# Kernel tuning notes

Hardware: AMD Instinct MI355X
Metric: run time of the kernel (lower is better)

The kernel has to match this reference:

```python
"""Bidirectional hybrid encoder trunk: 4 layers of parallel head groups (Hymba-style).

Each layer:
  h = RMSNorm(x)
  p = h @ W_in   (one combined projection; columns partitioned among the head groups)
  group A (gMLP chunked spatial gating, 4 heads x 128 ch): u, v = gelu(p_A);
      out_A = u * (W_s[head] @ LayerNorm(v) + b[head]) within 128-position chunks (full, unmasked W_s)
  group B (GLA, 4 heads, d_k=64, d_v=128): chunked gated linear attention with a low-rank
      data-dependent diagonal decay, one scan forward (diagonal included) and one backward
      (diagonal excluded) with separate decay parameters, summed; per-head RMSNorm, swish output gate
  x = x + concat(out_A, out_B) @ W_out
  h = RMSNorm(x); z = dwconv3_centred(h @ W_up); x = x + (silu(z_gate) * z_val) @ W_down
Final RMSNorm.
Input x: (BATCH, SEQ, D_MODEL) float32. Output: (BATCH, SEQ, D_MODEL).
"""
import jax, jax.numpy as jnp
from jax import lax

D_MODEL = 1024
BATCH = 2
SEQ = 8192
DEPTH = 4

D_MIX = D_MODEL
A_WIDTH = D_MIX // 2
B_WIDTH = D_MIX - A_WIDTH
A_HEADS = 4
A_HEAD_DIM = A_WIDTH // A_HEADS
CHUNK = 128
B_HEADS = 4
B_VAL_DIM = B_WIDTH // B_HEADS
B_KEY_DIM = B_VAL_DIM // 2
QK_WIDTH = B_HEADS * B_KEY_DIM
GATE_RANK = 16
GATE_NORMALIZER = 16.0
N_IN = 2 * A_WIDTH + 2 * QK_WIDTH + 2 * B_WIDTH + 2 * GATE_RANK
D_FF = 2816
CONV_WIDTH = 3
EPS = 1e-6


def _split_points():
    sizes = [A_WIDTH, A_WIDTH, QK_WIDTH, QK_WIDTH, B_WIDTH, B_WIDTH, GATE_RANK, GATE_RANK]
    pts, acc = [], 0
    for s in sizes[:-1]:
        acc += s
        pts.append(acc)
    return pts


def _rmsnorm(x, g):
    xf = x.astype(jnp.float32)
    y = xf * lax.rsqrt(jnp.mean(xf * xf, axis=-1, keepdims=True) + EPS)
    return (y * g.astype(jnp.float32)).astype(x.dtype)


def _layernorm(x, g, b):
    xf = x.astype(jnp.float32)
    mu = jnp.mean(xf, axis=-1, keepdims=True)
    var = jnp.mean(jnp.square(xf - mu), axis=-1, keepdims=True)
    y = (xf - mu) * lax.rsqrt(var + EPS)
    return (y * g.astype(jnp.float32) + b.astype(jnp.float32)).astype(x.dtype)


def _spatial_gating(u, v, w_s, b_s, ln_g, ln_b):
    bsz, s = u.shape[0], u.shape[1]
    n = s // CHUNK
    vn = _layernorm(v, ln_g, ln_b).reshape(bsz, n, CHUNK, A_HEADS, A_HEAD_DIM)
    mixed = jnp.einsum('hij,bnjhd->bnihd', w_s, vn) + b_s.T[None, None, :, :, None]
    return u * mixed.reshape(bsz, s, A_HEADS, A_HEAD_DIM)


def _gla_chunked(q, k, v, log_a, include_diag):
    bsz, s, h, dk = q.shape
    dv = v.shape[-1]
    n = s // CHUNK
    f32 = jnp.float32
    qc = q.astype(f32).reshape(bsz, n, CHUNK, h, dk)
    kc = k.astype(f32).reshape(bsz, n, CHUNK, h, dk)
    vc = v.astype(f32).reshape(bsz, n, CHUNK, h, dv)
    cum = jnp.cumsum(log_a.astype(f32).reshape(bsz, n, CHUNK, h, dk), axis=2)
    cum_last = cum[:, :, -1:]
    q_dec = qc * jnp.exp(cum)
    k_inv = kc * jnp.exp(-cum)
    k_to_end = kc * jnp.exp(cum_last - cum)
    scores = jnp.einsum('bnihd,bnjhd->bnhij', q_dec, k_inv)
    mask = jnp.tril(jnp.ones((CHUNK, CHUNK), dtype=bool), k=0 if include_diag else -1)
    scores = jnp.where(mask, scores, 0.0)
    o_intra = jnp.einsum('bnhij,bnjhe->bnihe', scores, vc)
    d_state = jnp.einsum('bnjhd,bnjhe->bnhde', k_to_end, vc)
    chunk_decay = jnp.exp(cum_last[:, :, 0])

    def step(state, inp):
        ds, dec = inp
        return state * dec[..., None] + ds, state

    s0 = jnp.zeros((bsz, h, dk, dv), f32)
    _, states = lax.scan(step, s0, (jnp.swapaxes(d_state, 0, 1), jnp.swapaxes(chunk_decay, 0, 1)))
    states = jnp.swapaxes(states, 0, 1)
    o_inter = jnp.einsum('bnihd,bnhde->bnihe', q_dec, states)
    return (o_intra + o_inter).reshape(bsz, s, h, dv)


def _dwconv_centred(z, w, b):
    s = z.shape[1]
    half = CONV_WIDTH // 2
    zp = jnp.pad(z, ((0, 0), (half, half), (0, 0)))
    out = b
    for t in range(CONV_WIDTH):
        out = out + zp[:, t:t + s] * w[t]
    return out


def setup_inputs(seed: int = 0) -> dict:
    key = jax.random.key(seed)
    ks = jax.random.split(key, 20)
    f32 = jnp.float32
    nrm = lambda k, shape, scale: jax.random.normal(k, shape, f32) * scale
    return {
        "x": nrm(ks[0], (BATCH, SEQ, D_MODEL), 1.0),
        "g_mix": 1.0 + nrm(ks[1], (DEPTH, D_MODEL), 0.02),
        "w_in": nrm(ks[2], (DEPTH, D_MODEL, N_IN), D_MODEL ** -0.5),
        "w_s": nrm(ks[3], (DEPTH, A_HEADS, CHUNK, CHUNK), CHUNK ** -0.5),
        "b_s": 1.0 + nrm(ks[4], (DEPTH, A_HEADS, CHUNK), 0.1),
        "ln_g": 1.0 + nrm(ks[5], (DEPTH, A_HEADS, A_HEAD_DIM), 0.02),
        "ln_b": nrm(ks[6], (DEPTH, A_HEADS, A_HEAD_DIM), 0.02),
        "w_gate_f": nrm(ks[7], (DEPTH, GATE_RANK, QK_WIDTH), GATE_RANK ** -0.5),
        "b_gate_f": nrm(ks[8], (DEPTH, QK_WIDTH), 0.1),
        "w_gate_b": nrm(ks[9], (DEPTH, GATE_RANK, QK_WIDTH), GATE_RANK ** -0.5),
        "b_gate_b": nrm(ks[10], (DEPTH, QK_WIDTH), 0.1),
        "g_gla": 1.0 + nrm(ks[11], (DEPTH, B_HEADS, B_VAL_DIM), 0.02),
        "w_out": nrm(ks[12], (DEPTH, D_MIX, D_MODEL), D_MIX ** -0.5),
        "g_ffn": 1.0 + nrm(ks[13], (DEPTH, D_MODEL), 0.02),
        "w_up": nrm(ks[14], (DEPTH, D_MODEL, 2 * D_FF), D_MODEL ** -0.5),
        "conv_w": nrm(ks[15], (DEPTH, CONV_WIDTH, 2 * D_FF), CONV_WIDTH ** -0.5),
        "conv_b": nrm(ks[16], (DEPTH, 2 * D_FF), 0.02),
        "w_down": nrm(ks[17], (DEPTH, D_FF, D_MODEL), D_FF ** -0.5),
        "g_final": 1.0 + nrm(ks[18], (D_MODEL,), 0.02),
    }


def reference(x, g_mix, w_in, w_s, b_s, ln_g, ln_b, w_gate_f, b_gate_f, w_gate_b, b_gate_b,
              g_gla, w_out, g_ffn, w_up, conv_w, conv_b, w_down, g_final):
    bsz, s, _ = x.shape
    pts = _split_points()
    q_scale = B_KEY_DIM ** -0.5
    for l in range(DEPTH):
        h = _rmsnorm(x, g_mix[l])
        p = h @ w_in[l]
        pa_u, pa_v, pq, pk, pv, pg, r_f, r_b = jnp.split(p, pts, axis=-1)
        u = jax.nn.gelu(pa_u, approximate=False).reshape(bsz, s, A_HEADS, A_HEAD_DIM)
        va = jax.nn.gelu(pa_v, approximate=False).reshape(bsz, s, A_HEADS, A_HEAD_DIM)
        out_a = _spatial_gating(u, va, w_s[l], b_s[l], ln_g[l], ln_b[l])
        q = pq.reshape(bsz, s, B_HEADS, B_KEY_DIM) * q_scale
        k = pk.reshape(bsz, s, B_HEADS, B_KEY_DIM)
        vb = pv.reshape(bsz, s, B_HEADS, B_VAL_DIM)
        la_f = (jax.nn.log_sigmoid((r_f @ w_gate_f[l] + b_gate_f[l]).astype(jnp.float32))
                / GATE_NORMALIZER).reshape(bsz, s, B_HEADS, B_KEY_DIM)
        la_b = (jax.nn.log_sigmoid((r_b @ w_gate_b[l] + b_gate_b[l]).astype(jnp.float32))
                / GATE_NORMALIZER).reshape(bsz, s, B_HEADS, B_KEY_DIM)
        o_fwd = _gla_chunked(q, k, vb, la_f, True)
        o_bwd = jnp.flip(_gla_chunked(jnp.flip(q, 1), jnp.flip(k, 1), jnp.flip(vb, 1),
                                      jnp.flip(la_b, 1), False), 1)
        o = (o_fwd + o_bwd).astype(x.dtype)
        out_b = _rmsnorm(o, g_gla[l]) * jax.nn.silu(pg.reshape(bsz, s, B_HEADS, B_VAL_DIM))
        mixed = jnp.concatenate([out_a.reshape(bsz, s, A_WIDTH),
                                 out_b.reshape(bsz, s, B_WIDTH)], axis=-1)
        x = x + mixed @ w_out[l]
        h = _rmsnorm(x, g_ffn[l])
        z = _dwconv_centred(h @ w_up[l], conv_w[l], conv_b[l])
        z_gate, z_val = jnp.split(z, [D_FF], axis=-1)
        x = x + (jax.nn.silu(z_gate) * z_val) @ w_down[l]
    return _rmsnorm(x, g_final)
```

## Files before the change

kernel.hip:

```cpp
#include <hip/hip_runtime.h>
#include <hip/hip_cooperative_groups.h>
#include <cstdio>
#include <cstdint>
namespace pg8 {
#define PG8_LAS __attribute__((address_space(3)))
typedef unsigned short bf16_t;
typedef short bf16x8 __attribute__((ext_vector_type(8)));
typedef float f32x4 __attribute__((ext_vector_type(4)));
typedef unsigned u32x4 __attribute__((ext_vector_type(4)));
constexpr int BM = 256, BK = 64, HALF = 128, HTB = HALF * BK * 2  , STAGE_BYTES = 8 * HTB, NXCD = 8, WGM = 8;

__host__ __device__ __forceinline__ int lds_byte(int r, int c) { const int st = (r >> 4) * 2 + (c >> 5), rr = r & 15, cc = c & 31, ob = rr * 64 + cc * 2; return st * 1024 + (ob ^ (((ob >> 9) & 1) << 5)); }
__host__ __device__ __forceinline__ void stage_rc(int b, int& R, int& C) { const int st = b / 1024, sb = b % 1024, swz = sb ^ (((sb >> 9) & 1) << 5); R = (st >> 1) * 16 + swz / 64; C = (st & 1) * 32 + (swz % 64) / 2; }
__host__ __device__ __forceinline__ int perm32(int rho) { const int n = rho >> 4, i = rho & 15; return 8 * (i >> 2) + 4 * n + (i & 3); }

struct Unit { int pm, pn; };
struct Gemm { const bf16_t* A; const bf16_t* Bt; int M, N, K; };

struct StaticOrder {
    int nM, nN, nwg, G, c;
    __host__ __device__ void init(int M, int N, int G_, int c_) { nM = M / BM; nN = N / BM; nwg = nM * nN; G = G_; c = c_; }
    __host__ __device__ bool next(int i, Unit& u) const {
        const long L = (long)i * G + c; if (L >= nwg) return false;
        int wgid = (int)L; { const int q = nwg / NXCD, r = nwg % NXCD, xcd = wgid % NXCD, off = wgid / NXCD; wgid = (xcd < r ? xcd * (q + 1) : r * (q + 1) + (xcd - r) * q) + off; }
        const int nig = WGM * nN, gid = wgid / nig, fm = gid * WGM, gsz = (nM - fm) < WGM ? (nM - fm) : WGM;
        u.pm = fm + ((wgid % nig) % gsz); u.pn = (wgid % nig) / gsz; return true;
    }
    __device__ __forceinline__ void a_ready(const Unit&) const {}
    __device__ __forceinline__ void done(const Unit&) const {}
};

__device__ __forceinline__ unsigned cvt_pk_bf16(float lo, float hi) { unsigned r; asm volatile("v_cvt_pk_bf16_f32 %0, %1, %2" : "=v"(r) : "v"(lo), "v"(hi)); return r; }
typedef float f32x2 __attribute__((ext_vector_type(2)));
__device__ __forceinline__ f32x2 gelu_pk(f32x2 v) {
    const f32x2 av = __builtin_elementwise_abs(v), d = av * 0.2316418882f + 1.0f;
    f32x2 t; t.x = __builtin_amdgcn_rcpf(d.x); t.y = __builtin_amdgcn_rcpf(d.y);
    f32x2 q = t * 0.5307027145f + (-0.7265760135f); q = q * t + 0.7107068705f; q = q * t + (-0.142248368f); q = q * t + 0.127414796f; q = q * t;
    const f32x2 s = (v * v) * (-0.72134752044f);
    f32x2 e; e.x = __builtin_amdgcn_exp2f(s.x); e.y = __builtin_amdgcn_exp2f(s.y);
    return __builtin_elementwise_max(v, (f32x2){0.f, 0.f}) - av * (q * e);
}

template <int ACT  > struct EpiBf16 {
    static constexpr bool PERM = true, AFTER_DRAIN = false; static_assert(ACT == 0 || ACT == 1, "EpiBf16: ACT is 0 (none) or 1 (gelu_pk)");
    bf16_t* O; int ldc; const float* bias; int split_cols; size_t split_stride; float scale0;
    __device__ __forceinline__ void operator()(const f32x4 (&acc)[2][2][4][2], const Unit& u, int wr, int wc, int fr, int fq) const {
        const int row0 = u.pm * BM + wr * 64 + fr; int colt = u.pn * BM; bf16_t* base = O;
        float sc = 1.f; if (split_cols) { const int t = colt / split_cols; base += (size_t)t * split_stride; colt -= t * split_cols; if (t == 0) sc = scale0; }
        const int col0 = colt + wc * 32 + 8 * fq, bcol0 = u.pn * BM + wc * 32 + 8 * fq;
        f32x4 bv[2][2];
#pragma unroll
        for (int bj = 0; bj < 2; ++bj)
#pragma unroll
            for (int n = 0; n < 2; ++n) bv[bj][n] = bias ? *(const f32x4*)(bias + bcol0 + bj * HALF + 4 * n) : (f32x4){0.f, 0.f, 0.f, 0.f};
#pragma unroll
        for (int ai = 0; ai < 2; ++ai)
#pragma unroll
            for (int m = 0; m < 4; ++m) { bf16_t* rowp = base + (size_t)(row0 + ai * HALF + m * 16) * ldc + col0;
#pragma unroll
                for (int bj = 0; bj < 2; ++bj) { f32x4 v0 = acc[ai][bj][m][0] + bv[bj][0], v1 = acc[ai][bj][m][1] + bv[bj][1];
                    if (ACT == 1) { f32x2 a = gelu_pk((f32x2){v0[0], v0[1]}), b = gelu_pk((f32x2){v0[2], v0[3]}), c = gelu_pk((f32x2){v1[0], v1[1]}), d = gelu_pk((f32x2){v1[2], v1[3]});
                        v0 = (f32x4){a.x, a.y, b.x, b.y}; v1 = (f32x4){c.x, c.y, d.x, d.y}; }
                    v0 = v0 * sc; v1 = v1 * sc; u32x4 w; w.x = cvt_pk_bf16(v0[0], v0[1]); w.y = cvt_pk_bf16(v0[2], v0[3]); w.z = cvt_pk_bf16(v1[0], v1[1]); w.w = cvt_pk_bf16(v1[2], v1[3]);
                    *(u32x4*)(rowp + bj * HALF) = w; } }
    }
};
template <class Epi, class Sched, bool ALIGN_EPI = false, bool SP2 = false>
__device__ __forceinline__ void gemm_phase(PG8_LAS unsigned char* lds, const Gemm g, const Sched& S, const Epi& E, const int tid) {
    const int wid = __builtin_amdgcn_readfirstlane(tid >> 6), lane = tid & 63, wr = wid >> 2, wc = wid & 3, fr = lane & 15, fq = lane >> 4;
    const int K = g.K, nt = K / BK;
    unsigned voffA[2], voffB[2];
#pragma unroll
    for (int i = 0; i < 2; ++i) { int R, C; stage_rc(tid * 16 + i * 8192, R, C); const int Rb = Epi::PERM ? ((R & ~31) + perm32(R & 31)) : R;
// ... 323 lines not shown
                const float rs = row_rstd(ss, row);
#pragma unroll
                for (int bj = 0; bj < 2; ++bj) { const f32x4 v0 = acc[ai][bj][m][0] * rs, v1 = acc[ai][bj][m][1] * rs;
                    u32x4 w; w.x = pk2(v0[0], v0[1]); w.y = pk2(v0[2], v0[3]); w.z = pk2(v1[0], v1[1]); w.w = pk2(v1[2], v1[3]);
                    *(u32x4*)(rowp + bj * 128) = w; } }
    }
};
template <bool LAST>
struct EpiRes16 {
    static constexpr bool PERM = true, AFTER_DRAIN = true, APERM = false;
    bf16* xb; float* out; float* ssp; const float* gfin; unsigned* pcnt;
    __device__ __forceinline__ void fused(f32x4 (&acc)[2][2][4][2], const pg8::Unit& u, int wr, int wc, int fr, int fq, PG8_LAS unsigned char* lds, int wid, int lane) const {
        const int row0 = u.pm * 256 + wr * 64 + fr, col0 = u.pn * 256 + wc * 32 + 8 * fq;
        PG8_LAS float* part = (PG8_LAS float*)lds;
        PG8_LAS float* rtab = (PG8_LAS float*)(lds + 4096);
        u32x4 xva[2][4][2];
#pragma unroll
        for (int ai = 0; ai < 2; ++ai)
#pragma unroll
            for (int m = 0; m < 4; ++m)
#pragma unroll
                for (int bj = 0; bj < 2; ++bj) xva[ai][m][bj] = *(const u32x4*)(xb + (size_t)(row0 + ai * 128 + m * 16) * D + col0 + bj * 128);
        f32x4 gq[2][2];
        if (LAST) {
#pragma unroll
            for (int bj = 0; bj < 2; ++bj) { gq[bj][0] = *(const f32x4*)(gfin + col0 + bj * 128); gq[bj][1] = *(const f32x4*)(gfin + col0 + bj * 128 + 4); } }
#pragma unroll
        for (int ai = 0; ai < 2; ++ai)
#pragma unroll
            for (int m = 0; m < 4; ++m) { const int row = row0 + ai * 128 + m * 16; const size_t off = (size_t)row * D + col0; float sq = 0.f;
#pragma unroll
                for (int bj = 0; bj < 2; ++bj) { const u32x4 xv = xva[ai][m][bj];
                    const f32x4 x0 = (f32x4){bf_lo(xv.x), bf_hi(xv.x), bf_lo(xv.y), bf_hi(xv.y)} + acc[ai][bj][m][0], x1 = (f32x4){bf_lo(xv.z), bf_hi(xv.z), bf_lo(xv.w), bf_hi(xv.w)} + acc[ai][bj][m][1];
                    { const f32x4 s4 = x0 * x0 + x1 * x1; sq += (s4[0] + s4[1]) + (s4[2] + s4[3]); }
                    if (LAST) { acc[ai][bj][m][0] = x0; acc[ai][bj][m][1] = x1; }
                    else *(u32x4*)(xb + off + bj * 128) = (u32x4){pk2(x0[0], x0[1]), pk2(x0[2], x0[3]), pk2(x1[0], x1[1]), pk2(x1[2], x1[3])}; }
                sq += __shfl_xor(sq, 16); sq += __shfl_xor(sq, 32);
                if (fq == 0) part[(ai * 128 + wr * 64 + m * 16 + fr) * 4 + wc] = sq; }
        asm volatile("s_waitcnt lgkmcnt(0)" ::: "memory"); __builtin_amdgcn_s_barrier(); asm volatile("" ::: "memory");
        const int t = wid * 64 + lane;
        float own = 0.f;
        if (t < 256) { const f32x4 p = *(const PG8_LAS f32x4*)(part + t * 4); own = (p[0] + p[1]) + (p[2] + p[3]); }
        if (!LAST) { if (t < 256) ssp[(size_t)(u.pm * 256 + t) * 4 + u.pn] = own; }
        else {
            if (t < 256) __hip_atomic_store(ssp + (size_t)(u.pm * 256 + t) * 4 + u.pn, own, __ATOMIC_RELAXED, __HIP_MEMORY_SCOPE_AGENT);
            asm volatile("s_waitcnt vmcnt(0)" ::: "memory");
            if (wid < 4 && lane == 0) __hip_atomic_fetch_add(pcnt + 64 * u.pm, 1u, __ATOMIC_RELAXED, __HIP_MEMORY_SCOPE_AGENT);
            if (wid == 0) {
                for (unsigned sp = 0; sp < (1u << 20); ++sp) {
                    if ((unsigned)__builtin_amdgcn_readfirstlane((int)__hip_atomic_load(pcnt + 64 * u.pm, __ATOMIC_RELAXED, __HIP_MEMORY_SCOPE_AGENT)) >= 16u) break;
                    __builtin_amdgcn_s_sleep(2);
                }
                __builtin_amdgcn_fence(__ATOMIC_ACQUIRE, "agent");
            }
            asm volatile("s_waitcnt vmcnt(0) lgkmcnt(0)" ::: "memory"); __builtin_amdgcn_s_barrier(); asm volatile("" ::: "memory");
            if (t < 256) { const float* sp4 = ssp + (size_t)(u.pm * 256 + t) * 4; float q4[4];
#pragma unroll
                for (int k = 0; k < 4; ++k) q4[k] = __hip_atomic_load(sp4 + k, __ATOMIC_RELAXED, __HIP_MEMORY_SCOPE_AGENT);
                rtab[t] = rsqrtf(((q4[0] + q4[1]) + (q4[2] + q4[3])) * (1.f / D) + EPS); }
            asm volatile("s_waitcnt vmcnt(0) lgkmcnt(0)" ::: "memory"); __builtin_amdgcn_s_barrier(); asm volatile("" ::: "memory");
#pragma unroll
            for (int ai = 0; ai < 2; ++ai)
#pragma unroll
                for (int m = 0; m < 4; ++m) { const float rs = rtab[ai * 128 + wr * 64 + m * 16 + fr]; const size_t off = (size_t)(row0 + ai * 128 + m * 16) * D + col0;
#pragma unroll
                    for (int bj = 0; bj < 2; ++bj) { *(f32x4*)(out + off + bj * 128) = acc[ai][bj][m][0] * rs * gq[bj][0]; *(f32x4*)(out + off + bj * 128 + 4) = acc[ai][bj][m][1] * rs * gq[bj][1]; } }
        }
// ... 148 lines not shown
    }
}
__device__ __forceinline__ void stage_rbuf(const bf16* P, int row0, LAS unsigned char* lds, int tid) {
    const int r = tid >> 2, part = tid & 3;
    const u32x4 v = *(const u32x4*)(P + (size_t)(row0 + r) * NINP + 2560 + part * 8);
    LAS f32x4* dst = (LAS f32x4*)(lds + RBUF_OFF + (r * 32 + part * 8) * 4);
    dst[0] = (f32x4){bf_lo(v.x), bf_hi(v.x), bf_lo(v.y), bf_hi(v.y)};
    dst[1] = (f32x4){bf_lo(v.z), bf_hi(v.z), bf_lo(v.w), bf_hi(v.w)};
}
template <bool LN>
__device__ __forceinline__ void stage_T(const bf16* P, int row0, int col0, LAS unsigned char* buf, int wave, int lane, const float* lng, const float* lnb) {
    float a[16], b[16];
    const bf16* src = P + (size_t)(row0 + 16 * wave) * NINP + col0 + 2 * lane;
#pragma unroll
    for (int s = 0; s < 16; ++s) { const unsigned v = *(const unsigned*)(src + (size_t)s * NINP); a[s] = bf_lo(v); b[s] = bf_hi(v); }
    if (LN) {
        const f32x2 g = *(const f32x2*)(lng + 2 * lane), bb = *(const f32x2*)(lnb + 2 * lane);
#pragma unroll
        for (int s = 0; s < 16; ++s) {
            const float mu = wave_sum(a[s] + b[s]) * (1.f / 128.f);
            const float da = a[s] - mu, db = b[s] - mu;
            const float rstd = rsqrtf(wave_sum(da * da + db * db) * (1.f / 128.f) + EPS);
            a[s] = da * rstd * g.x + bb.x; b[s] = db * rstd * g.y + bb.y;
        }
    }
    LAS u32x4* d0 = (LAS u32x4*)(buf + ((2 * lane) * LDT + 16 * wave) * 2);
    LAS u32x4* d1 = (LAS u32x4*)(buf + ((2 * lane + 1) * LDT + 16 * wave) * 2);
    d0[0] = (u32x4){pk2(a[0], a[1]), pk2(a[2], a[3]), pk2(a[4], a[5]), pk2(a[6], a[7])};
    d0[1] = (u32x4){pk2(a[8], a[9]), pk2(a[10], a[11]), pk2(a[12], a[13]), pk2(a[14], a[15])};
    d1[0] = (u32x4){pk2(b[0], b[1]), pk2(b[2], b[3]), pk2(b[4], b[5]), pk2(b[6], b[7])};
    d1[1] = (u32x4){pk2(b[8], b[9]), pk2(b[10], b[11]), pk2(b[12], b[13]), pk2(b[14], b[15])};
}
struct CumState { float cf[2][8], cb[2][8], tf[2], tb[2]; };
__device__ __forceinline__ void gate_dir(const float* wg, const float* bgp, const LAS unsigned char* rb, float (&la)[2][8]) {
    f32x2 wv[16];
#pragma unroll
    for (int t = 0; t < 16; ++t) wv[t] = *(const f32x2*)(wg + t * 256);
    const f32x2 bv = *(const f32x2*)bgp;
#pragma unroll
    for (int s = 0; s < 8; ++s) {
        const LAS f32x4* r = (const LAS f32x4*)(rb + s * 128);
        f32x2 pp = bv;
#pragma unroll
        for (int q = 0; q < 4; ++q) { const f32x4 rv = r[q];
#pragma unroll
            for (int e = 0; e < 4; ++e) pp = __builtin_elementwise_fma((f32x2){rv[e], rv[e]}, wv[4 * q + e], pp); }
        la[0][s] = logsig_f(pp.x) * (0.0625f * 1.44269504089f); la[1][s] = logsig_f(pp.y) * (0.0625f * 1.44269504089f);
        if (s & 1) __builtin_amdgcn_sched_barrier(0);
    }
}
__device__ __forceinline__ void compute_cum(const Args& a, int l, int h, LAS unsigned char* lds, int wave, int lane, CumState& C) {
    const int p = lane & 31, seg = 2 * wave + (lane >> 5);
    const int co = l * 256 + h * 64 + 2 * p;
    const LAS unsigned char* rb = lds + RBUF_OFF + (8 * seg) * 128;
    gate_dir(a.in[7] + (size_t)l * 16 * 256 + h * 64 + 2 * p, a.in[8] + co, rb, C.cf);
    { float r0 = 0.f, r1 = 0.f;
#pragma unroll
      for (int s = 0; s < 8; ++s) { r0 += C.cf[0][s]; r1 += C.cf[1][s]; C.cf[0][s] = r0; C.cf[1][s] = r1; } }
    __builtin_amdgcn_sched_barrier(0);
    gate_dir(a.in[9] + (size_t)l * 16 * 256 + h * 64 + 2 * p, a.in[10] + co, rb + 64, C.cb);
    { float r0 = 0.f, r1 = 0.f;
#pragma unroll
      for (int s = 7; s >= 0; --s) { r0 += C.cb[0][s]; r1 += C.cb[1][s]; C.cb[0][s] = r0; C.cb[1][s] = r1; } }
    __builtin_amdgcn_sched_barrier(0);
    LAS float* tot = (LAS float*)(lds + TOT_OFF);
    *(LAS f32x2*)(tot + seg * 64 + 2 * p) = (f32x2){C.cf[0][7], C.cf[1][7]};
    *(LAS f32x2*)(tot + (16 + seg) * 64 + 2 * p) = (f32x2){C.cb[0][0], C.cb[1][0]};
    LBAR();
    float of0 = 0.f, of1 = 0.f, tf0 = 0.f, tf1 = 0.f, ob0 = 0.f, ob1 = 0.f, tb0 = 0.f, tb1 = 0.f;
#pragma unroll
    for (int sg = 0; sg < 16; ++sg) {
        const f32x2 x = *(const LAS f32x2*)(tot + sg * 64 + 2 * p), y = *(const LAS f32x2*)(tot + (16 + sg) * 64 + 2 * p);
        tf0 += x.x; tf1 += x.y; tb0 += y.x; tb1 += y.y;
        if (sg < seg) { of0 += x.x; of1 += x.y; }
        if (sg > seg) { ob0 += y.x; ob1 += y.y; }
    }
#pragma unroll
    for (int s = 0; s < 8; ++s) { C.cf[0][s] += of0; C.cf[1][s] += of1; C.cb[0][s] += ob0; C.cb[1][s] += ob1; }
    C.tf[0] = tf0; C.tf[1] = tf1; C.tb[0] = tb0; C.tb[1] = tb1;
    __builtin_amdgcn_sched_barrier(0);
}
__device__ __forceinline__ void mixer_a_item(const Args& a, int l, int item, LAS unsigned char* lds, int tid, int wave, int lane) {
    asm volatile("" : "+v"(tid)); lane = tid & 63;
    const int h = item & 3, row0 = (item >> 2) * 128;
    const bf16* P = (const bf16*)(a.ws + WS_P);
    const int p = lane & 31, seg = 2 * wave + (lane >> 5);
    LBAR();
    unsigned kraw[8];
    { const bf16* kp = P + (size_t)(row0 + 8 * seg) * NINP + 1280 + h * 64 + 2 * p;
#pragma unroll
    for (int s = 0; s < 8; ++s) kraw[s] = *(const unsigned*)(kp + (size_t)s * NINP); }
    stage_rbuf(P, row0, lds, tid);
    stage_T<false>(P, row0, 1536 + h * 128, lds + MB0, wave, lane, nullptr, nullptr);
    LBAR();
    CumState C; compute_cum(a, l, h, lds, wave, lane, C);
    { f32x4* cq = (f32x4*)(a.ws + WS_CUM) + (size_t)item * 4096 + tid;
      cq[0] = (f32x4){C.cf[0][0], C.cf[0][1], C.cf[0][2], C.cf[0][3]}; cq[512] = (f32x4){C.cf[0][4], C.cf[0][5], C.cf[0][6], C.cf[0][7]};
      cq[1024] = (f32x4){C.cf[1][0], C.cf[1][1], C.cf[1][2], C.cf[1][3]}; cq[1536] = (f32x4){C.cf[1][4], C.cf[1][5], C.cf[1][6], C.cf[1][7]};
      cq[2048] = (f32x4){C.cb[0][0], C.cb[0][1], C.cb[0][2], C.cb[0][3]}; cq[2560] = (f32x4){C.cb[0][4], C.cb[0][5], C.cb[0][6], C.cb[0][7]};
      cq[3072] = (f32x4){C.cb[1][0], C.cb[1][1], C.cb[1][2], C.cb[1][3]}; cq[3584] = (f32x4){C.cb[1][4], C.cb[1][5], C.cb[1][6], C.cb[1][7]}; }
    float k0[8], k1[8];
#pragma unroll
    for (int s = 0; s < 8; ++s) { k0[s] = bf_lo(kraw[s]); k1[s] = bf_hi(kraw[s]); }
    {
        const f32x2 tf2 = (f32x2){C.tf[0], C.tf[1]}, tb2 = (f32x2){C.tb[0], C.tb[1]};
        float ef0[8], ef1[8], eb0[8], eb1[8];
#pragma unroll
        for (int s = 0; s < 8; ++s) {
            const f32x2 k2 = (f32x2){k0[s], k1[s]};
            const f32x2 af = tf2 - (f32x2){C.cf[0][s], C.cf[1][s]}, ab = tb2 - (f32x2){C.cb[0][s], C.cb[1][s]};
            const f32x2 rf = k2 * (f32x2){__builtin_amdgcn_exp2f(af.x), __builtin_amdgcn_exp2f(af.y)}, rb2 = k2 * (f32x2){__builtin_amdgcn_exp2f(ab.x), __builtin_amdgcn_exp2f(ab.y)};
            ef0[s] = rf.x; ef1[s] = rf.y; eb0[s] = rb2.x; eb1[s] = rb2.y;
        }
        *(LAS u32x4*)(lds + MB2 + ((2 * p) * LDT + 8 * seg) * 2) = (u32x4){pk2(ef0[0], ef0[1]), pk2(ef0[2], ef0[3]), pk2(ef0[4], ef0[5]), pk2(ef0[6], ef0[7])};
        *(LAS u32x4*)(lds + MB2 + ((2 * p + 1) * LDT + 8 * seg) * 2) = (u32x4){pk2(ef1[0], ef1[1]), pk2(ef1[2], ef1[3]), pk2(ef1[4], ef1[5]), pk2(ef1[6], ef1[7])};
        *(LAS u32x4*)(lds + MB2 + ((64 + 2 * p) * LDT + 8 * seg) * 2) = (u32x4){pk2(eb0[0], eb0[1]), pk2(eb0[2], eb0[3]), pk2(eb0[4], eb0[5]), pk2(eb0[6], eb0[7])};
        *(LAS u32x4*)(lds + MB2 + ((64 + 2 * p + 1) * LDT + 8 * seg) * 2) = (u32x4){pk2(eb1[0], eb1[1]), pk2(eb1[2], eb1[3]), pk2(eb1[4], eb1[5]), pk2(eb1[6], eb1[7])};
    }
    if (seg == 0) { float* dec = (float*)(a.ws + WS_DEC) + (size_t)item * 128;
        *(f32x2*)(dec + 2 * p) = (f32x2){__builtin_amdgcn_exp2f(C.tf[0]), __builtin_amdgcn_exp2f(C.tf[1])}; *(f32x2*)(dec + 64 + 2 * p) = (f32x2){__builtin_amdgcn_exp2f(C.tb[0]), __builtin_amdgcn_exp2f(C.tb[1])}; }
    LBAR();
    const int dir = wave >> 2, r0 = 32 * (wave & 3), fr = lane & 15, fq = lane >> 4;
    float* DS = (float*)(a.ws + WS_DS) + (size_t)(item * 2 + dir) * 8192 + (r0 + 4 * fq) * 64 + fr;
#pragma unroll
    for (int n = 0; n < 4; ++n) {
        f32x4 acc[2] = {(f32x4){0.f, 0.f, 0.f, 0.f}, (f32x4){0.f, 0.f, 0.f, 0.f}};
        mma_rc<2, 4>((const LAS bf16*)(lds + MB0), LDT, r0, (const LAS bf16*)(lds + MB2) + dir * 64 * LDT, LDT, 16 * n, acc, lane);
#pragma unroll
        for (int t = 0; t < 2; ++t)
#pragma unroll
            for (int r = 0; r < 4; ++r) DS[(16 * t + r) * 64 + 16 * n] = acc[t][r];
    }
}
__device__ __forceinline__ void mixer_scan(const Args& a, int tid) {
    const float* DS = (const float*)(a.ws + WS_DS); const float* DEC = (const float*)(a.ws + WS_DEC); bf16* ST = (bf16*)(a.ws + WS_ST);
    for (int gid = blockIdx.x * NTHR + tid; gid < 16 * 8192; gid += gridDim.x * NTHR) {
        const int elem = gid & 8191, sq = gid >> 13, b = sq >> 3, h = (sq >> 1) & 3, dir = sq & 1;
        const long blk0 = (long)(((b * 64) * 4 + h) * 2 + dir) + (dir ? 63 * 8 : 0); const long bstep = dir ? -8 : 8;
        const float* dsp = DS + blk0 * 8192 + elem; const float* dcp = DEC + blk0 * 64 + (elem & 63); bf16* stp = ST + blk0 * 8192 + elem;
        float ds[64], dc[64];
#pragma unroll
        for (int s = 0; s < 64; ++s) { ds[s] = dsp[(long)s * bstep * 8192]; dc[s] = dcp[(long)s * bstep * 64]; }
        float S = 0.f;
#pragma unroll
        for (int s = 0; s < 64; ++s) { stp[(long)s * bstep * 8192] = (bf16)f2bf(S); S = S * dc[s] + ds[s]; }
    }
}
__device__ __forceinline__ void mixer_c_gla(const Args& a, int l, int item, LAS unsigned char* lds, int tid, int wave, int lane) {
    asm volatile("" : "+v"(tid)); lane = tid & 63;
    const int h = item & 3, row0 = (item >> 2) * 128;
    const bf16* P = (const bf16*)(a.ws + WS_P); bf16* MIX = (bf16*)(a.ws + WS_MIX); const bf16* ST = (const bf16*)(a.ws + WS_ST);
    __syncthreads();
    stage_rbuf(P, row0, lds, tid);
    stage_T<false>(P, row0, 1536 + h * 128, lds + MB0, wave, lane, nullptr, nullptr);
    __syncthreads();
    CumState C; compute_cum(a, l, h, lds, wave, lane, C);
    const int p = lane & 31, seg = 2 * wave + (lane >> 5);
    const bf16* prb = P + (size_t)(row0 + 8 * seg) * NINP + h * 64 + 2 * p;
    LAS unsigned char* qdb = lds + MB2 + (8 * seg * LDT + 2 * p) * 2; LAS unsigned char* kib = lds + MB3 + (8 * seg * LDK + 2 * p) * 2;
#pragma unroll
    for (int s = 0; s < 8; ++s) {
        const bf16* pr = prb + (size_t)s * NINP;
        const unsigned qv = *(const unsigned*)(pr + 1024), kv = *(const unsigned*)(pr + 1280);
        const float q0 = bf_lo(qv), q1 = bf_hi(qv), k0 = bf_lo(kv), k1 = bf_hi(kv);
        *(LAS unsigned*)(qdb + s * LDT * 2) = pk2(q0 * __expf(C.cf[0][s]), q1 * __expf(C.cf[1][s]));
        *(LAS unsigned*)(qdb + s * LDT * 2 + 128) = pk2(q0 * __expf(C.cb[0][s]), q1 * __expf(C.cb[1][s]));
        *(LAS unsigned*)(kib + s * LDK * 2) = pk2(k0 * __expf(-C.cf[0][s]), k1 * __expf(-C.cf[1][s]));
        *(LAS unsigned*)(kib + (128 + s) * LDK * 2) = pk2(k0 * __expf(-C.cb[0][s]), k1 * __expf(-C.cb[1][s]));
        if (s & 1) __builtin_amdgcn_sched_barrier(0);
    }
    __syncthreads();
    const int fr = lane & 15, fq = lane >> 4, w = wave;
#pragma unroll
    for (int t = 0; t < 8; ++t) {
        f32x4 sf[1] = {(f32x4){0.f, 0.f, 0.f, 0.f}}, sb[1] = {(f32x4){0.f, 0.f, 0.f, 0.f}};
        if (t <= w) mma_rc<1, 2>((const LAS bf16*)(lds + MB3), LDK, 16 * t, (const LAS bf16*)(lds + MB2), LDT, 16 * w, sf, lane);
        if (t >= w) mma_rc<1, 2>((const LAS bf16*)(lds + MB3) + 128 * LDK, LDK, 16 * t, (const LAS bf16*)(lds + MB2) + 64, LDT, 16 * w, sb, lane);
        const int i = 16 * w + fr, j0 = 16 * t + 4 * fq;
        float v[4];
#pragma unroll
        for (int r = 0; r < 4; ++r) v[r] = (j0 + r <= i) ? sf[0][r] : sb[0][r];
        *(LAS u32x2*)(lds + MB1 + (i * LDT + 4 * fq) * 2 + 32 * t) = (u32x2){pk2(v[0], v[1]), pk2(v[2], v[3])};
    }
    __syncthreads();
#pragma unroll
    for (int q = 0; q < 4; ++q) { const int c = tid + NTHR * q, dir = c >> 10, cc = c & 1023, e = cc >> 3, part = cc & 7;
        const u32x4 v = *(const u32x4*)(ST + (size_t)(item * 2 + dir) * 8192 + e * 64 + part * 8);
        *(LAS u32x4*)(lds + MB3 + (e * LDT + dir * 64 + part * 8) * 2) = v; }
    f32x4 acc[8];
#pragma unroll
    for (int t = 0; t < 8; ++t) acc[t] = (f32x4){0.f, 0.f, 0.f, 0.f};
    mma_rc<8, 4>((const LAS bf16*)(lds + MB0), LDT, 0, (const LAS bf16*)(lds + MB1), LDT, 16 * w, acc, lane);
    __syncthreads();
    mma_rc<8, 4>((const LAS bf16*)(lds + MB3), LDT, 0, (const LAS bf16*)(lds + MB2), LDT, 16 * w, acc, lane);
    float ss = 0.f;
#pragma unroll
    for (int t = 0; t < 8; ++t) ss += (acc[t][0] * acc[t][0] + acc[t][1] * acc[t][1]) + (acc[t][2] * acc[t][2] + acc[t][3] * acc[t][3]);
    ss += __shfl_xor(ss, 16); ss += __shfl_xor(ss, 32);
    const float rstd = rsqrtf(ss * (1.f / 128.f) + EPS);
    const int row = row0 + 16 * w + fr;
    const bf16* pg = P + (size_t)row * NINP + 2048 + h * 128 + 4 * fq; const float* gg = a.in[11] + (size_t)(l * 4 + h) * 128 + 4 * fq;
    bf16* mo = MIX + (size_t)row * D + 512 + h * 128 + 4 * fq;
#pragma unroll
    for (int t = 0; t < 8; ++t) { const u32x2 gv = *(const u32x2*)(pg + 16 * t); const f32x4 g4 = *(const f32x4*)(gg + 16 * t);
        const float o0 = acc[t][0] * rstd * g4[0] * silu_f(bf_lo(gv.x)), o1 = acc[t][1] * rstd * g4[1] * silu_f(bf_hi(gv.x));
        const float o2 = acc[t][2] * rstd * g4[2] * silu_f(bf_lo(gv.y)), o3 = acc[t][3] * rstd * g4[3] * silu_f(bf_hi(gv.y));
        *(u32x2*)(mo + 16 * t) = (u32x2){pk2(o0, o1), pk2(o2, o3)}; }
}
__device__ __forceinline__ void mixer_c_gmlp(const Args& a, int l, int item, LAS unsigned char* lds, int tid, int wave, int lane) {
    asm volatile("" : "+v"(tid)); lane = tid & 63;
    const int h = item & 3, row0 = (item >> 2) * 128;
    const bf16* P = (const bf16*)(a.ws + WS_P); bf16* MIX = (bf16*)(a.ws + WS_MIX);
    __syncthreads();
    { const float* Ws = a.in[3] + (size_t)(l * 4 + h) * 16384; const int r = tid >> 2, cp = (tid & 3) * 32;
#pragma unroll
      for (int q = 0; q < 4; ++q) { const f32x4 x0 = *(const f32x4*)(Ws + r * 128 + cp + 8 * q), x1 = *(const f32x4*)(Ws + r * 128 + cp + 8 * q + 4);
          *(LAS u32x4*)(lds + MB1 + (r * LDT + cp + 8 * q) * 2) = (u32x4){pk2(x0[0], x0[1]), pk2(x0[2], x0[3]), pk2(x1[0], x1[1]), pk2(x1[2], x1[3])}; } }
    stage_T<true>(P, row0, 512 + h * 128, lds + MB0, wave, lane, a.in[5] + (size_t)(l * 4 + h) * 128, a.in[6] + (size_t)(l * 4 + h) * 128);
    __syncthreads();
    const int fr = lane & 15, fq = lane >> 4, w = wave;
    f32x4 acc[8];
#pragma unroll
    for (int t = 0; t < 8; ++t) acc[t] = (f32x4){0.f, 0.f, 0.f, 0.f};
    mma_rc<8, 4>((const LAS bf16*)(lds + MB0), LDT, 0, (const LAS bf16*)(lds + MB1), LDT, 16 * w, acc, lane);
    const float bsv = a.in[4][(size_t)(l * 4 + h) * 128 + 16 * w + fr];
    const int row = row0 + 16 * w + fr;
    const bf16* up = P + (size_t)row * NINP + h * 128 + 4 * fq; bf16* mo = MIX + (size_t)row * D + h * 128 + 4 * fq;
#pragma unroll
    for (int t = 0; t < 8; ++t) { const u32x2 uv = *(const u32x2*)(up + 16 * t);
        const float o0 = bf_lo(uv.x) * (acc[t][0] + bsv), o1 = bf_hi(uv.x) * (acc[t][1] + bsv), o2 = bf_lo(uv.y) * (acc[t][2] + bsv), o3 = bf_hi(uv.y) * (acc[t][3] + bsv);
        *(u32x2*)(mo + 16 * t) = (u32x2){pk2(o0, o1), pk2(o2, o3)}; }
}
__device__ __forceinline__ void mixer_gla_item(const Args& a, int l, int item, LAS unsigned char* lds, int tid, int wave, int lane, const XcdBarrier& xb, const bool first) {
    asm volatile("" : "+v"(tid)); lane = tid & 63;
    const int h = item & 3, row0 = (item >> 2) * 128;
    const bf16* P = (const bf16*)(a.ws + WS_P); bf16* MIX = (bf16*)(a.ws + WS_MIX); const bf16* ST = (const bf16*)(a.ws + WS_ST);
    const int p = lane & 31, seg = 2 * wave + (lane >> 5), fr = lane & 15, fq = lane >> 4, w = wave;
    const int orow = row0 + 16 * w + fr;
    LBAR();
    unsigned vraw[16];
    { const bf16* src = P + (size_t)(row0 + 16 * wave) * NINP + 1536 + h * 128 + 2 * lane;
#pragma unroll
      for (int s = 0; s < 16; ++s) vraw[s] = *(const unsigned*)(src + (size_t)s * NINP); }
    unsigned qv[8], kv[8];
    { const bf16* prb = P + (size_t)(row0 + 8 * seg) * NINP + h * 64 + 2 * p;
#pragma unroll
      for (int s = 0; s < 8; ++s) { qv[s] = *(const unsigned*)(prb + (size_t)s * NINP + 1024); kv[s] = *(const unsigned*)(prb + (size_t)s * NINP + 1280); } }
    f32x4 cq[8];
    { const f32x4* cp = (const f32x4*)(a.ws + WS_CUM) + (size_t)item * 4096 + tid;
#pragma unroll
      for (int j = 0; j < 8; ++j) cq[j] = cp[512 * j]; }
    u32x2 pgv[8];
    { const bf16* pg = P + (size_t)orow * NINP + 2048 + h * 128 + 4 * fq;
#pragma unroll
      for (int t = 0; t < 8; ++t) pgv[t] = *(const u32x2*)(pg + 16 * t); }
    { LAS u32x4* d0 = (LAS u32x4*)(lds + MB0 + ((2 * lane) * LDT + 16 * wave) * 2); LAS u32x4* d1 = (LAS u32x4*)(lds + MB0 + ((2 * lane + 1) * LDT + 16 * wave) * 2);
#define LO2(x, y) (((x) & 0xffffu) | ((y) << 16))
#define HI2(x, y) (((x) >> 16) | ((y) & 0xffff0000u))
      d0[0] = (u32x4){LO2(vraw[0], vraw[1]), LO2(vraw[2], vraw[3]), LO2(vraw[4], vraw[5]), LO2(vraw[6], vraw[7])};
      d0[1] = (u32x4){LO2(vraw[8], vraw[9]), LO2(vraw[10], vraw[11]), LO2(vraw[12], vraw[13]), LO2(vraw[14], vraw[15])};
      d1[0] = (u32x4){HI2(vraw[0], vraw[1]), HI2(vraw[2], vraw[3]), HI2(vraw[4], vraw[5]), HI2(vraw[6], vraw[7])};
      d1[1] = (u32x4){HI2(vraw[8], vraw[9]), HI2(vraw[10], vraw[11]), HI2(vraw[12], vraw[13]), HI2(vraw[14], vraw[15])}; }
    CumState C;
#pragma unroll
// ... 7 lines not shown
        const f32x2 qf = q2 * ef, qb = q2 * eb, kf = k2 * nf, kb = k2 * nb;
        *(LAS unsigned*)(qdb + s * LDT * 2) = pk2(qf.x, qf.y);
        *(LAS unsigned*)(qdb + s * LDT * 2 + 128) = pk2(qb.x, qb.y);
        *(LAS unsigned*)(kib + s * LDK * 2) = pk2(kf.x, kf.y);
        *(LAS unsigned*)(kib + (128 + s) * LDK * 2) = pk2(kb.x, kb.y);
        if (s & 1) __builtin_amdgcn_sched_barrier(0);
      } }
    LBAR();
    if (first) xcd_wait(xb, tid);
    u32x4 stv[4];
#pragma unroll
    for (int q = 0; q < 4; ++q) { const int c = tid + NTHR * q, dir = c >> 10, cc = c & 1023; stv[q] = *(const u32x4*)(ST + (size_t)(item * 2 + dir) * 8192 + (cc >> 3) * 64 + (cc & 7) * 8); }
#pragma unroll
    for (int t = 0; t < 8; ++t) {
        f32x4 sf[1] = {(f32x4){0.f, 0.f, 0.f, 0.f}}, sb[1] = {(f32x4){0.f, 0.f, 0.f, 0.f}};
        if (t <= w) mma_rc<1, 2>((const LAS bf16*)(lds + MB3), LDK, 16 * t, (const LAS bf16*)(lds + MB2), LDT, 16 * w, sf, lane);
        if (t >= w) mma_rc<1, 2>((const LAS bf16*)(lds + MB3) + 128 * LDK, LDK, 16 * t, (const LAS bf16*)(lds + MB2) + 64, LDT, 16 * w, sb, lane);
        const int i = 16 * w + fr, j0 = 16 * t + 4 * fq;
        float v[4];
#pragma unroll
        for (int r = 0; r < 4; ++r) v[r] = (j0 + r <= i) ? sf[0][r] : sb[0][r];
        *(LAS u32x2*)(lds + MB1 + (i * LDT + 4 * fq) * 2 + 32 * t) = (u32x2){pk2(v[0], v[1]), pk2(v[2], v[3])};
    }
    LBAR();
#pragma unroll
    for (int q = 0; q < 4; ++q) { const int c = tid + NTHR * q, dir = c >> 10, cc = c & 1023; *(LAS u32x4*)(lds + MB3 + ((cc >> 3) * LDT + dir * 64 + (cc & 7) * 8) * 2) = stv[q]; }
    f32x4 acc[8];
#pragma unroll
    for (int t = 0; t < 8; ++t) acc[t] = (f32x4){0.f, 0.f, 0.f, 0.f};
    mma_rc<8, 4>((const LAS bf16*)(lds + MB0), LDT, 0, (const LAS bf16*)(lds + MB1), LDT, 16 * w, acc, lane);
    LBAR();
    mma_rc<8, 4>((const LAS bf16*)(lds + MB3), LDT, 0, (const LAS bf16*)(lds + MB2), LDT, 16 * w, acc, lane);
    {   float ss = 0.f;
        { f32x4 s4 = acc[0] * acc[0];
#pragma unroll
          for (int t = 1; t < 8; ++t) s4 = __builtin_elementwise_fma(acc[t], acc[t], s4);
          ss = (s4[0] + s4[1]) + (s4[2] + s4[3]); }
        ss += __shfl_xor(ss, 16); ss += __shfl_xor(ss, 32);
        const float rstd = rsqrtf(ss * (1.f / 128.f) + EPS);
        const float* gg = a.in[11] + (size_t)(l * 4 + h) * 128 + 4 * fq; bf16* mo = MIX + (size_t)orow * D + 512 + h * 128 + 4 * fq;
        f32x4 g4a[8];
#pragma unroll
        for (int t = 0; t < 8; ++t) g4a[t] = *(const f32x4*)(gg + 16 * t);
#pragma unroll
        for (int t = 0; t < 8; ++t) { const f32x4 g4 = g4a[t];
            const f32x4 ov4 = (acc[t] * rstd) * g4 * silu4((f32x4){bf_lo(pgv[t].x), bf_hi(pgv[t].x), bf_lo(pgv[t].y), bf_hi(pgv[t].y)});
            const float o0 = ov4[0], o1 = ov4[1], o2 = ov4[2], o3 = ov4[3];
            *(u32x2*)(mo + 16 * t) = (u32x2){pk2(o0, o1), pk2(o2, o3)}; } }
}
__device__ __forceinline__ void mixer_gmlp_item(const Args& a, int l, int item, LAS unsigned char* lds, int tid, int wave, int lane) {
    asm volatile("" : "+v"(tid)); lane = tid & 63;
    const int h = item & 3, row0 = (item >> 2) * 128;
    const bf16* P = (const bf16*)(a.ws + WS_P); bf16* MIX = (bf16*)(a.ws + WS_MIX);
    const int fr = lane & 15, fq = lane >> 4, w = wave;
    const int orow = row0 + 16 * w + fr;
    LBAR();
    f32x4 wsv[8];
    { const float* Ws = a.in[3] + (size_t)(l * 4 + h) * 16384 + (tid >> 2) * 128 + (tid & 3) * 32;
#pragma unroll
      for (int q = 0; q < 8; ++q) wsv[q] = *(const f32x4*)(Ws + 4 * q); }
    unsigned araw[16];
    { const bf16* src = P + (size_t)(row0 + 16 * wave) * NINP + 512 + h * 128 + 2 * lane;
#pragma unroll
      for (int s = 0; s < 16; ++s) araw[s] = *(const unsigned*)(src + (size_t)s * NINP); }
    u32x2 uv[8];
    { const bf16* up = P + (size_t)orow * NINP + h * 128 + 4 * fq;
#pragma unroll
      for (int t = 0; t < 8; ++t) uv[t] = *(const u32x2*)(up + 16 * t); }
    { const int r = tid >> 2, cp = (tid & 3) * 32;
#pragma unroll
// ... 220 lines not shown
```

Before: 2.046 ms.

## Hoist gate weight loads, rewrite gelu select and sum-of-squares reductions

Moves the gate weight and bias loads for both scan directions to the start of the GLA cumulative-gate item, so their global-memory latency can overlap with the P staging. The gelu approximation now uses a sign select instead of max and abs. The vectorised FMA sum-of-squares in the residual RMSNorm and the GLA output norm is replaced by scalar tree sums. Two unused mixer functions are deleted. Holding the hoisted weights raises register pressure, and the reduction rewrites slightly change rounding order.

Measured after the change: 2.043 ms. Within noise of the previous version (-0.2%).

```diff
diff --git a/kernel.hip b/kernel.hip
--- a/kernel.hip
+++ b/kernel.hip
@@ -38,7 +38,8 @@
     f32x2 q = t * 0.5307027145f + (-0.7265760135f); q = q * t + 0.7107068705f; q = q * t + (-0.142248368f); q = q * t + 0.127414796f; q = q * t;
     const f32x2 s = (v * v) * (-0.72134752044f);
     f32x2 e; e.x = __builtin_amdgcn_exp2f(s.x); e.y = __builtin_amdgcn_exp2f(s.y);
-    return __builtin_elementwise_max(v, (f32x2){0.f, 0.f}) - av * (q * e);
+    const f32x2 m = v * (q * e), r = v - m;
+    f32x2 o; o.x = v.x < 0.f ? m.x : r.x; o.y = v.y < 0.f ? m.y : r.y; return o;
 }
 
 template <int ACT  > struct EpiBf16 {
@@ -428,7 +429,7 @@
 #pragma unroll
                 for (int bj = 0; bj < 2; ++bj) { const u32x4 xv = xva[ai][m][bj];
                     const f32x4 x0 = (f32x4){bf_lo(xv.x), bf_hi(xv.x), bf_lo(xv.y), bf_hi(xv.y)} + acc[ai][bj][m][0], x1 = (f32x4){bf_lo(xv.z), bf_hi(xv.z), bf_lo(xv.w), bf_hi(xv.w)} + acc[ai][bj][m][1];
-                    { const f32x4 s4 = x0 * x0 + x1 * x1; sq += (s4[0] + s4[1]) + (s4[2] + s4[3]); }
+                    sq += ((x0[0] * x0[0] + x0[1] * x0[1]) + (x0[2] * x0[2] + x0[3] * x0[3])) + ((x1[0] * x1[0] + x1[1] * x1[1]) + (x1[2] * x1[2] + x1[3] * x1[3]));
                     if (LAST) { acc[ai][bj][m][0] = x0; acc[ai][bj][m][1] = x1; }
                     else *(u32x4*)(xb + off + bj * 128) = (u32x4){pk2(x0[0], x0[1]), pk2(x0[2], x0[3]), pk2(x1[0], x1[1]), pk2(x1[2], x1[3])}; }
                 sq += __shfl_xor(sq, 16); sq += __shfl_xor(sq, 32);
@@ -643,11 +644,8 @@
     d1[1] = (u32x4){pk2(b[8], b[9]), pk2(b[10], b[11]), pk2(b[12], b[13]), pk2(b[14], b[15])};
 }
 struct CumState { float cf[2][8], cb[2][8], tf[2], tb[2]; };
-__device__ __forceinline__ void gate_dir(const float* wg, const float* bgp, const LAS unsigned char* rb, float (&la)[2][8]) {
-    f32x2 wv[16];
-#pragma unroll
-    for (int t = 0; t < 16; ++t) wv[t] = *(const f32x2*)(wg + t * 256);
-    const f32x2 bv = *(const f32x2*)bgp;
+struct GateW { f32x2 wf[16], wb[16], bf, bb; };
+__device__ __forceinline__ void gate_dir(const f32x2 (&wv)[16], const f32x2 bv, const LAS unsigned char* rb, float (&la)[2][8]) {
 #pragma unroll
     for (int s = 0; s < 8; ++s) {
         const LAS f32x4* r = (const LAS f32x4*)(rb + s * 128);
@@ -660,16 +658,15 @@
         if (s & 1) __builtin_amdgcn_sched_barrier(0);
     }
 }
-__device__ __forceinline__ void compute_cum(const Args& a, int l, int h, LAS unsigned char* lds, int wave, int lane, CumState& C) {
+__device__ __forceinline__ void compute_cum(const GateW& gwt, LAS unsigned char* lds, int wave, int lane, CumState& C) {
     const int p = lane & 31, seg = 2 * wave + (lane >> 5);
-    const int co = l * 256 + h * 64 + 2 * p;
     const LAS unsigned char* rb = lds + RBUF_OFF + (8 * seg) * 128;
-    gate_dir(a.in[7] + (size_t)l * 16 * 256 + h * 64 + 2 * p, a.in[8] + co, rb, C.cf);
+    gate_dir(gwt.wf, gwt.bf, rb, C.cf);
     { float r0 = 0.f, r1 = 0.f;
 #pragma unroll
       for (int s = 0; s < 8; ++s) { r0 += C.cf[0][s]; r1 += C.cf[1][s]; C.cf[0][s] = r0; C.cf[1][s] = r1; } }
     __builtin_amdgcn_sched_barrier(0);
-    gate_dir(a.in[9] + (size_t)l * 16 * 256 + h * 64 + 2 * p, a.in[10] + co, rb + 64, C.cb);
+    gate_dir(gwt.wb, gwt.bb, rb + 64, C.cb);
     { float r0 = 0.f, r1 = 0.f;
 #pragma unroll
       for (int s = 7; s >= 0; --s) { r0 += C.cb[0][s]; r1 += C.cb[1][s]; C.cb[0][s] = r0; C.cb[1][s] = r1; } }
@@ -697,6 +694,11 @@
     const bf16* P = (const bf16*)(a.ws + WS_P);
     const int p = lane & 31, seg = 2 * wave + (lane >> 5);
     LBAR();
+    GateW gwt;
+    { const int co = l * 256 + h * 64 + 2 * p; const float* wgf = a.in[7] + (size_t)l * 16 * 256 + h * 64 + 2 * p; const float* wgb = a.in[9] + (size_t)l * 16 * 256 + h * 64 + 2 * p;
+#pragma unroll
+      for (int t = 0; t < 16; ++t) { gwt.wf[t] = *(const f32x2*)(wgf + t * 256); gwt.wb[t] = *(const f32x2*)(wgb + t * 256); }
+      gwt.bf = *(const f32x2*)(a.in[8] + co); gwt.bb = *(const f32x2*)(a.in[10] + co); }
     unsigned kraw[8];
     { const bf16* kp = P + (size_t)(row0 + 8 * seg) * NINP + 1280 + h * 64 + 2 * p;
 #pragma unroll
@@ -704,7 +706,7 @@
     stage_rbuf(P, row0, lds, tid);
     stage_T<false>(P, row0, 1536 + h * 128, lds + MB0, wave, lane, nullptr, nullptr);
     LBAR();
-    CumState C; compute_cum(a, l, h, lds, wave, lane, C);
+    CumState C; compute_cum(gwt, lds, wave, lane, C);
     { f32x4* cq = (f32x4*)(a.ws + WS_CUM) + (size_t)item * 4096 + tid;
       cq[0] = (f32x4){C.cf[0][0], C.cf[0][1], C.cf[0][2], C.cf[0][3]}; cq[512] = (f32x4){C.cf[0][4], C.cf[0][5], C.cf[0][6], C.cf[0][7]};
       cq[1024] = (f32x4){C.cf[1][0], C.cf[1][1], C.cf[1][2], C.cf[1][3]}; cq[1536] = (f32x4){C.cf[1][4], C.cf[1][5], C.cf[1][6], C.cf[1][7]};
@@ -756,91 +758,6 @@
 #pragma unroll
         for (int s = 0; s < 64; ++s) { stp[(long)s * bstep * 8192] = (bf16)f2bf(S); S = S * dc[s] + ds[s]; }
     }
-}
-__device__ __forceinline__ void mixer_c_gla(const Args& a, int l, int item, LAS unsigned char* lds, int tid, int wave, int lane) {
-    asm volatile("" : "+v"(tid)); lane = tid & 63;
-    const int h = item & 3, row0 = (item >> 2) * 128;
-    const bf16* P = (const bf16*)(a.ws + WS_P); bf16* MIX = (bf16*)(a.ws + WS_MIX); const bf16* ST = (const bf16*)(a.ws + WS_ST);
-    __syncthreads();
-    stage_rbuf(P, row0, lds, tid);
-    stage_T<false>(P, row0, 1536 + h * 128, lds + MB0, wave, lane, nullptr, nullptr);
-    __syncthreads();
-    CumState C; compute_cum(a, l, h, lds, wave, lane, C);
-    const int p = lane & 31, seg = 2 * wave + (lane >> 5);
-    const bf16* prb = P + (size_t)(row0 + 8 * seg) * NINP + h * 64 + 2 * p;
-    LAS unsigned char* qdb = lds + MB2 + (8 * seg * LDT + 2 * p) * 2; LAS unsigned char* kib = lds + MB3 + (8 * seg * LDK + 2 * p) * 2;
-#pragma unroll
-    for (int s = 0; s < 8; ++s) {
-        const bf16* pr = prb + (size_t)s * NINP;
-        const unsigned qv = *(const unsigned*)(pr + 1024), kv = *(const unsigned*)(pr + 1280);
-        const float q0 = bf_lo(qv), q1 = bf_hi(qv), k0 = bf_lo(kv), k1 = bf_hi(kv);
-        *(LAS unsigned*)(qdb + s * LDT * 2) = pk2(q0 * __expf(C.cf[0][s]), q1 * __expf(C.cf[1][s]));
-        *(LAS unsigned*)(qdb + s * LDT * 2 + 128) = pk2(q0 * __expf(C.cb[0][s]), q1 * __expf(C.cb[1][s]));
-        *(LAS unsigned*)(kib + s * LDK * 2) = pk2(k0 * __expf(-C.cf[0][s]), k1 * __expf(-C.cf[1][s]));
-        *(LAS unsigned*)(kib + (128 + s) * LDK * 2) = pk2(k0 * __expf(-C.cb[0][s]), k1 * __expf(-C.cb[1][s]));
-        if (s & 1) __builtin_amdgcn_sched_barrier(0);
-    }
-    __syncthreads();
-    const int fr = lane & 15, fq = lane >> 4, w = wave;
-#pragma unroll
-    for (int t = 0; t < 8; ++t) {
-        f32x4 sf[1] = {(f32x4){0.f, 0.f, 0.f, 0.f}}, sb[1] = {(f32x4){0.f, 0.f, 0.f, 0.f}};
-        if (t <= w) mma_rc<1, 2>((const LAS bf16*)(lds + MB3), LDK, 16 * t, (const LAS bf16*)(lds + MB2), LDT, 16 * w, sf, lane);
-        if (t >= w) mma_rc<1, 2>((const LAS bf16*)(lds + MB3) + 128 * LDK, LDK, 16 * t, (const LAS bf16*)(lds + MB2) + 64, LDT, 16 * w, sb, lane);
-        const int i = 16 * w + fr, j0 = 16 * t + 4 * fq;
-        float v[4];
-#pragma unroll
-        for (int r = 0; r < 4; ++r) v[r] = (j0 + r <= i) ? sf[0][r] : sb[0][r];
-        *(LAS u32x2*)(lds + MB1 + (i * LDT + 4 * fq) * 2 + 32 * t) = (u32x2){pk2(v[0], v[1]), pk2(v[2], v[3])};
-    }
-    __syncthreads();
-#pragma unroll
-    for (int q = 0; q < 4; ++q) { const int c = tid + NTHR * q, dir = c >> 10, cc = c & 1023, e = cc >> 3, part = cc & 7;
-        const u32x4 v = *(const u32x4*)(ST + (size_t)(item * 2 + dir) * 8192 + e * 64 + part * 8);
-        *(LAS u32x4*)(lds + MB3 + (e * LDT + dir * 64 + part * 8) * 2) = v; }
-    f32x4 acc[8];
-#pragma unroll
-    for (int t = 0; t < 8; ++t) acc[t] = (f32x4){0.f, 0.f, 0.f, 0.f};
-    mma_rc<8, 4>((const LAS bf16*)(lds + MB0), LDT, 0, (const LAS bf16*)(lds + MB1), LDT, 16 * w, acc, lane);
-    __syncthreads();
-    mma_rc<8, 4>((const LAS bf16*)(lds + MB3), LDT, 0, (const LAS bf16*)(lds + MB2), LDT, 16 * w, acc, lane);
-    float ss = 0.f;
-#pragma unroll
-    for (int t = 0; t < 8; ++t) ss += (acc[t][0] * acc[t][0] + acc[t][1] * acc[t][1]) + (acc[t][2] * acc[t][2] + acc[t][3] * acc[t][3]);
-    ss += __shfl_xor(ss, 16); ss += __shfl_xor(ss, 32);
-    const float rstd = rsqrtf(ss * (1.f / 128.f) + EPS);
-    const int row = row0 + 16 * w + fr;
-    const bf16* pg = P + (size_t)row * NINP + 2048 + h * 128 + 4 * fq; const float* gg = a.in[11] + (size_t)(l * 4 + h) * 128 + 4 * fq;
-    bf16* mo = MIX + (size_t)row * D + 512 + h * 128 + 4 * fq;
-#pragma unroll
-    for (int t = 0; t < 8; ++t) { const u32x2 gv = *(const u32x2*)(pg + 16 * t); const f32x4 g4 = *(const f32x4*)(gg + 16 * t);
-        const float o0 = acc[t][0] * rstd * g4[0] * silu_f(bf_lo(gv.x)), o1 = acc[t][1] * rstd * g4[1] * silu_f(bf_hi(gv.x));
-        const float o2 = acc[t][2] * rstd * g4[2] * silu_f(bf_lo(gv.y)), o3 = acc[t][3] * rstd * g4[3] * silu_f(bf_hi(gv.y));
-        *(u32x2*)(mo + 16 * t) = (u32x2){pk2(o0, o1), pk2(o2, o3)}; }
-}
-__device__ __forceinline__ void mixer_c_gmlp(const Args& a, int l, int item, LAS unsigned char* lds, int tid, int wave, int lane) {
-    asm volatile("" : "+v"(tid)); lane = tid & 63;
-    const int h = item & 3, row0 = (item >> 2) * 128;
-    const bf16* P = (const bf16*)(a.ws + WS_P); bf16* MIX = (bf16*)(a.ws + WS_MIX);
-    __syncthreads();
-    { const float* Ws = a.in[3] + (size_t)(l * 4 + h) * 16384; const int r = tid >> 2, cp = (tid & 3) * 32;
-#pragma unroll
-      for (int q = 0; q < 4; ++q) { const f32x4 x0 = *(const f32x4*)(Ws + r * 128 + cp + 8 * q), x1 = *(const f32x4*)(Ws + r * 128 + cp + 8 * q + 4);
-          *(LAS u32x4*)(lds + MB1 + (r * LDT + cp + 8 * q) * 2) = (u32x4){pk2(x0[0], x0[1]), pk2(x0[2], x0[3]), pk2(x1[0], x1[1]), pk2(x1[2], x1[3])}; } }
-    stage_T<true>(P, row0, 512 + h * 128, lds + MB0, wave, lane, a.in[5] + (size_t)(l * 4 + h) * 128, a.in[6] + (size_t)(l * 4 + h) * 128);
-    __syncthreads();
-    const int fr = lane & 15, fq = lane >> 4, w = wave;
-    f32x4 acc[8];
-#pragma unroll
-    for (int t = 0; t < 8; ++t) acc[t] = (f32x4){0.f, 0.f, 0.f, 0.f};
-    mma_rc<8, 4>((const LAS bf16*)(lds + MB0), LDT, 0, (const LAS bf16*)(lds + MB1), LDT, 16 * w, acc, lane);
-    const float bsv = a.in[4][(size_t)(l * 4 + h) * 128 + 16 * w + fr];
-    const int row = row0 + 16 * w + fr;
-    const bf16* up = P + (size_t)row * NINP + h * 128 + 4 * fq; bf16* mo = MIX + (size_t)row * D + h * 128 + 4 * fq;
-#pragma unroll
-    for (int t = 0; t < 8; ++t) { const u32x2 uv = *(const u32x2*)(up + 16 * t);
-        const float o0 = bf_lo(uv.x) * (acc[t][0] + bsv), o1 = bf_hi(uv.x) * (acc[t][1] + bsv), o2 = bf_lo(uv.y) * (acc[t][2] + bsv), o3 = bf_hi(uv.y) * (acc[t][3] + bsv);
-        *(u32x2*)(mo + 16 * t) = (u32x2){pk2(o0, o1), pk2(o2, o3)}; }
 }
 __device__ __forceinline__ void mixer_gla_item(const Args& a, int l, int item, LAS unsigned char* lds, int tid, int wave, int lane, const XcdBarrier& xb, const bool first) {
     asm volatile("" : "+v"(tid)); lane = tid & 63;
@@ -914,10 +831,8 @@
     LBAR();
     mma_rc<8, 4>((const LAS bf16*)(lds + MB3), LDT, 0, (const LAS bf16*)(lds + MB2), LDT, 16 * w, acc, lane);
     {   float ss = 0.f;
-        { f32x4 s4 = acc[0] * acc[0];
-#pragma unroll
-          for (int t = 1; t < 8; ++t) s4 = __builtin_elementwise_fma(acc[t], acc[t], s4);
-          ss = (s4[0] + s4[1]) + (s4[2] + s4[3]); }
+#pragma unroll
+        for (int t = 0; t < 8; ++t) ss += (acc[t][0] * acc[t][0] + acc[t][1] * acc[t][1]) + (acc[t][2] * acc[t][2] + acc[t][3] * acc[t][3]);
         ss += __shfl_xor(ss, 16); ss += __shfl_xor(ss, 32);
         const float rstd = rsqrtf(ss * (1.f / 128.f) + EPS);
         const float* gg = a.in[11] + (size_t)(l * 4 + h) * 128 + 4 * fq; bf16* mo = MIX + (size_t)orow * D + 512 + h * 128 + 4 * fq;
```
